# Kernel tuning notes

Hardware: AMD Instinct MI355X
Metric: run time of the kernel (lower is better)

The kernel has to match this reference:

```python
"""Hybrid post-norm (DeepNorm) residual block for a chunk-causal streaming encoder.

One trunk layer with parallel head groups (Hymba-style):
  h   = LayerNorm_in(x)                                  (stream normalised once at trunk entry)
  u   = h @ W_in  -> [pool values | q | k | v]           (single combined input projection)
  m   = concat(MultiScalePool(pool values), StickBreakingAttn(q, k, v)) @ W_out
  h   = LayerNorm_1(alpha * h + m)                       (DeepNorm post-norm)
  f   = relu(h @ W_1 + b_1)^2 @ W_2 + b_2                (squared-ReLU MLP)
  h   = LayerNorm_2(alpha * h + f)
Inputs: x (BATCH, SEQ, D_MODEL) float32 plus per-layer weights stacked on a leading DEPTH axis.
Output: (BATCH, SEQ, D_MODEL).
"""
import jax, jax.numpy as jnp
from jax import lax
import numpy as np

D_MODEL = 2048
BATCH = 2
SEQ = 4096
DEPTH = 1

CHUNK = 64
Q_BLOCK = 2 * CHUNK
POOL_WIDTH = D_MODEL // 2
POOL_WINDOWS = (2, 4, 8, 16)
POOL_GROUPS = len(POOL_WINDOWS)
POOL_GROUP_WIDTH = POOL_WIDTH // POOL_GROUPS
SB_WIDTH = D_MODEL - POOL_WIDTH
SB_HEAD_DIM = 128
SB_HEADS = SB_WIDTH // SB_HEAD_DIM
MIX_WIDTH = POOL_WIDTH + SB_WIDTH
IN_PROJ_WIDTH = POOL_WIDTH + 3 * SB_WIDTH
D_FF = 4 * D_MODEL
DEEPNORM_ALPHA = (2.0 * DEPTH) ** 0.25
DEEPNORM_BETA = (8.0 * DEPTH) ** -0.25
LN_EPS = 1e-5


def layer_norm(x, g, b):
    xf = x.astype(jnp.float32)
    mu = jnp.mean(xf, axis=-1, keepdims=True)
    var = jnp.mean(jnp.square(xf - mu), axis=-1, keepdims=True)
    y = (xf - mu) * lax.rsqrt(var + LN_EPS)
    return (y * g.astype(jnp.float32) + b.astype(jnp.float32)).astype(x.dtype)


def multi_scale_pool(u, w_pool, pool_scale):
    """u: (B, S, POOL_WIDTH). Group g takes the trailing mean over POOL_WINDOWS[g]
    positions (count of valid positions at the sequence start), minus the token,
    then a per-group linear map and a per-channel scale."""
    b, s, _ = u.shape
    ug = u.reshape(b, s, POOL_GROUPS, POOL_GROUP_WIDTH).astype(jnp.float32)
    csum = jnp.concatenate(
        [jnp.zeros((b, 1, POOL_GROUPS, POOL_GROUP_WIDTH), jnp.float32),
         jnp.cumsum(ug, axis=1)], axis=1)
    t = jnp.arange(s, dtype=jnp.int32)
    windows = jnp.asarray(POOL_WINDOWS, dtype=jnp.int32)
    start = jnp.maximum(t[:, None] + 1 - windows[None, :], 0)
    count = (t[:, None] + 1 - start).astype(jnp.float32)
    group_idx = jnp.arange(POOL_GROUPS, dtype=jnp.int32)[None, :]
    c_start = csum[:, start, group_idx]
    mean = (csum[:, 1:] - c_start) / count[None, :, :, None]
    y = mean - ug
    y = jnp.einsum('bsgc,gcd->bsgd', y, w_pool.astype(jnp.float32))
    y = y * pool_scale.astype(jnp.float32)[None, None]
    return y.reshape(b, s, POOL_WIDTH).astype(u.dtype)


def stick_breaking_attention(q, k, v):
    """q, k, v: (B, S, H, Dh). A[t,s] = beta[t,s] * prod_{s<j<t}(1 - beta[t,j]),
    beta = sigmoid(q_t . k_s / sqrt(Dh)), strictly causal (s < t), no softmax,
    no positional encoding. Swept over blocks of Q_BLOCK queries."""
    b, s, h, dh = q.shape
    n_blocks = s // Q_BLOCK
    scale = 1.0 / np.sqrt(dh).astype(np.float32)
    qb = q.reshape(b, n_blocks, Q_BLOCK, h, dh).transpose(1, 0, 2, 3, 4)
    key_pos = jnp.arange(s, dtype=jnp.int32)

    def one_block(args):
        qi, i = args
        z = jnp.einsum('bqhd,bkhd->bhqk', qi, k).astype(jnp.float32) * scale
        q_pos = i * Q_BLOCK + jnp.arange(Q_BLOCK, dtype=jnp.int32)
        mask = (key_pos[None, :] < q_pos[:, None])[None, None]
        log_not = jnp.where(mask, jax.nn.log_sigmoid(-z), 0.0)
        after = lax.cumsum(log_not, axis=3, reverse=True) - log_not
        a = jnp.where(mask, jnp.exp(jax.nn.log_sigmoid(z) + after), 0.0)
        return jnp.einsum('bhqk,bkhd->bqhd', a.astype(v.dtype), v)

    out = lax.map(one_block, (qb, jnp.arange(n_blocks, dtype=jnp.int32)))
    return out.transpose(1, 0, 2, 3, 4).reshape(b, s, h * dh)


def setup_inputs(seed: int = 0) -> dict:
    key = jax.random.key(seed)
    ks = jax.random.split(key, 16)
    f32 = jnp.float32
    x = jax.random.normal(ks[0], (BATCH, SEQ, D_MODEL), f32)
    ln_in_g = 1.0 + 0.02 * jax.random.normal(ks[1], (D_MODEL,), f32)
    ln_in_b = 0.02 * jax.random.normal(ks[2], (D_MODEL,), f32)
    w_in = jax.random.normal(ks[3], (DEPTH, D_MODEL, IN_PROJ_WIDTH), f32) * D_MODEL ** -0.5
    w_pool = jax.random.normal(ks[4], (DEPTH, POOL_GROUPS, POOL_GROUP_WIDTH, POOL_GROUP_WIDTH), f32) * POOL_GROUP_WIDTH ** -0.5
    pool_scale = 1.0 + 0.02 * jax.random.normal(ks[5], (DEPTH, POOL_GROUPS, POOL_GROUP_WIDTH), f32)
    w_out = jax.random.normal(ks[6], (DEPTH, MIX_WIDTH, D_MODEL), f32) * (MIX_WIDTH ** -0.5 * DEEPNORM_BETA)
    ln1_g = 1.0 + 0.02 * jax.random.normal(ks[7], (DEPTH, D_MODEL), f32)
    ln1_b = 0.02 * jax.random.normal(ks[8], (DEPTH, D_MODEL), f32)
    w_ff1 = jax.random.normal(ks[9], (DEPTH, D_MODEL, D_FF), f32) * D_MODEL ** -0.5
    b_ff1 = 0.02 * jax.random.normal(ks[10], (DEPTH, D_FF), f32)
    w_ff2 = jax.random.normal(ks[11], (DEPTH, D_FF, D_MODEL), f32) * (D_FF ** -0.5 * DEEPNORM_BETA)
    b_ff2 = 0.02 * jax.random.normal(ks[12], (DEPTH, D_MODEL), f32)
    ln2_g = 1.0 + 0.02 * jax.random.normal(ks[13], (DEPTH, D_MODEL), f32)
    ln2_b = 0.02 * jax.random.normal(ks[14], (DEPTH, D_MODEL), f32)
    return {"x": x, "ln_in_g": ln_in_g, "ln_in_b": ln_in_b, "w_in": w_in,
            "w_pool": w_pool, "pool_scale": pool_scale, "w_out": w_out,
            "ln1_g": ln1_g, "ln1_b": ln1_b, "w_ff1": w_ff1, "b_ff1": b_ff1,
            "w_ff2": w_ff2, "b_ff2": b_ff2, "ln2_g": ln2_g, "ln2_b": ln2_b}


def reference(x, ln_in_g, ln_in_b, w_in, w_pool, pool_scale, w_out,
              ln1_g, ln1_b, w_ff1, b_ff1, w_ff2, b_ff2, ln2_g, ln2_b):
    b, s, _ = x.shape
    h = layer_norm(x, ln_in_g, ln_in_b)
    for layer in range(DEPTH):
        u = jnp.einsum('bsd,de->bse', h, w_in[layer])
        u_pool = u[..., :POOL_WIDTH]
        q, k, v = jnp.split(u[..., POOL_WIDTH:], 3, axis=-1)
        q = q.reshape(b, s, SB_HEADS, SB_HEAD_DIM)
        k = k.reshape(b, s, SB_HEADS, SB_HEAD_DIM)
        v = v.reshape(b, s, SB_HEADS, SB_HEAD_DIM)
        y_pool = multi_scale_pool(u_pool, w_pool[layer], pool_scale[layer])
        y_sb = stick_breaking_attention(q, k, v)
        mix = jnp.concatenate([y_pool, y_sb], axis=-1)
        mix = jnp.einsum('bse,ed->bsd', mix, w_out[layer])
        h = layer_norm(DEEPNORM_ALPHA * h + mix, ln1_g[layer], ln1_b[layer])
        f = jnp.einsum('bsd,df->bsf', h, w_ff1[layer]) + b_ff1[layer]
        f = jnp.square(jax.nn.relu(f))
        f = jnp.einsum('bsf,fd->bsd', f, w_ff2[layer]) + b_ff2[layer]
        h = layer_norm(DEEPNORM_ALPHA * h + f, ln2_g[layer], ln2_b[layer])
    return h
```

## Files before the change

### kernel.hip

```cpp
#include <hip/hip_runtime.h>
#include <hip/hip_cooperative_groups.h>
#include <cstdio>
#include <cstdint>
namespace cg = cooperative_groups;

#ifndef MK_N_LAUNCHES
#define MK_N_LAUNCHES 1
#endif

#define LAS __attribute__((address_space(3)))
typedef unsigned short bf16_t;
typedef short bf16x8 __attribute__((ext_vector_type(8)));
typedef float f32x4 __attribute__((ext_vector_type(4)));
typedef float f32x16 __attribute__((ext_vector_type(16)));
typedef unsigned u32x4 __attribute__((ext_vector_type(4)));
typedef unsigned u32x2 __attribute__((ext_vector_type(2)));
typedef short s16x4 __attribute__((ext_vector_type(4)));

constexpr int BATCH = 2, SEQ = 4096, DM = 2048, M = BATCH * SEQ;
constexpr int POOLW = 1024, SBW = 1024, HD = 128, NH = 8, NIN = 4096, DFF = 8192;
constexpr float LN_EPS = 1e-5f;
constexpr float ALPHA = 1.189207115002721f;
constexpr int NWAVES = 8;

namespace pg8 {
constexpr int BM = 256, BK = 64, HALF = 128, HTB = HALF * BK * 2, STAGE_BYTES = 8 * HTB, NXCD = 8, WGM = 8;
__host__ __device__ __forceinline__ int lds_byte(int r, int c) { const int st = (r >> 4) * 2 + (c >> 5), rr = r & 15, cc = c & 31, ob = rr * 64 + cc * 2; return st * 1024 + (ob ^ (((ob >> 9) & 1) << 5)); }
__host__ __device__ __forceinline__ void stage_rc(int b, int& R, int& C) { const int st = b / 1024, sb = b % 1024, swz = sb ^ (((sb >> 9) & 1) << 5); R = (st >> 1) * 16 + swz / 64; C = (st & 1) * 32 + (swz % 64) / 2; }
__host__ __device__ __forceinline__ int perm32(int rho) { const int n = rho >> 4, i = rho & 15; return 8 * (i >> 2) + 4 * n + (i & 3); }

struct Unit { int pm, pn; };
struct Gemm { const bf16_t* A; const bf16_t* Bt; int M, N, K; int lda, ldb; int a_pn_bytes; };

struct StaticOrder {
    int nM, nN, nwg, G, c;
    __host__ __device__ void init(int M_, int N_, int G_, int c_) { nM = M_ / BM; nN = N_ / BM; nwg = nM * nN; G = G_; c = c_; }
    __host__ __device__ bool next(int i, Unit& u) const {
        const long L = (long)i * G + c; if (L >= nwg) return false;
        int wgid = (int)L; { const int q = nwg / NXCD, r = nwg % NXCD, xcd = wgid % NXCD, off = wgid / NXCD; wgid = (xcd < r ? xcd * (q + 1) : r * (q + 1) + (xcd - r) * q) + off; }
        const int nig = WGM * nN, gid = wgid / nig, fm = gid * WGM, gsz = (nM - fm) < WGM ? (nM - fm) : WGM;
        u.pm = fm + ((wgid % nig) % gsz); u.pn = (wgid % nig) / gsz; return true;
    }
};

__device__ __forceinline__ unsigned cvt_pk_bf16(float lo, float hi) { unsigned r; asm volatile("v_cvt_pk_bf16_f32 %0, %1, %2" : "=v"(r) : "v"(lo), "v"(hi)); return r; }

template <int ACT> struct EpiBf16 {
    static constexpr bool PERM = true;
    bf16_t* O; int ldc; const float* bias; const float* cscale;
    __device__ __forceinline__ void operator()(const f32x4 (&acc)[2][2][4][2], const Unit& u, int wr, int wc, int fr, int fq) const {
        const int row0 = u.pm * BM + wr * 64 + fr; const int col0 = u.pn * BM + wc * 32 + 8 * fq;
        f32x4 bv[2][2], sv[2][2];
#pragma unroll
        for (int bj = 0; bj < 2; ++bj)
#pragma unroll
            for (int n = 0; n < 2; ++n) { bv[bj][n] = bias ? *(const f32x4*)(bias + col0 + bj * HALF + 4 * n) : (f32x4){0.f, 0.f, 0.f, 0.f};
                                          sv[bj][n] = cscale ? *(const f32x4*)(cscale + col0 + bj * HALF + 4 * n) : (f32x4){1.f, 1.f, 1.f, 1.f}; }
#pragma unroll
        for (int ai = 0; ai < 2; ++ai)
#pragma unroll
            for (int m = 0; m < 4; ++m) { bf16_t* rowp = O + (size_t)(row0 + ai * HALF + m * 16) * ldc + col0;
#pragma unroll
                for (int bj = 0; bj < 2; ++bj) { f32x4 v0 = acc[ai][bj][m][0] + bv[bj][0], v1 = acc[ai][bj][m][1] + bv[bj][1];
                    if (ACT == 2) {
#pragma unroll
                        for (int e = 0; e < 4; ++e) { float a = fmaxf(v0[e], 0.f), b = fmaxf(v1[e], 0.f); v0[e] = a * a; v1[e] = b * b; } }
                    v0 = v0 * sv[bj][0]; v1 = v1 * sv[bj][1];
                    u32x4 w; w.x = cvt_pk_bf16(v0[0], v0[1]); w.y = cvt_pk_bf16(v0[2], v0[3]); w.z = cvt_pk_bf16(v1[0], v1[1]); w.w = cvt_pk_bf16(v1[2], v1[3]);
                    *(u32x4*)(rowp + bj * HALF) = w; } }
    }
};

struct EpiResF32 {
    static constexpr bool PERM = false;
    const float* src; float* out; int ldc; const float* bias; const float* mean; const float* rstd; const float* g; const float* b; float alpha;
    __device__ __forceinline__ void operator()(const f32x4 (&acc)[2][2][4][2], const Unit& u, int wr, int wc, int fr, int fq) const {
        const int col0 = u.pn * BM + wc * 32 + 4 * fq; const int row0 = u.pm * BM + wr * 64 + fr;
#pragma unroll
        for (int ai = 0; ai < 2; ++ai)
#pragma unroll
            for (int m = 0; m < 4; ++m) { const int r = row0 + ai * HALF + m * 16; const float mu = mean[r], rs = rstd[r]; const size_t off = (size_t)r * ldc + col0;
#pragma unroll
                for (int bj = 0; bj < 2; ++bj)
#pragma unroll
                    for (int n = 0; n < 2; ++n) { const int c = col0 + bj * HALF + n * 16;
                        const f32x4 gv = *(const f32x4*)(g + c), bv = *(const f32x4*)(b + c);
                        f32x4 biasv = bias ? *(const f32x4*)(bias + c) : (f32x4){0.f, 0.f, 0.f, 0.f};
                        const f32x4 s = *(const f32x4*)(src + off + bj * HALF + n * 16);
                        const f32x4 h = (s - mu) * rs * gv + bv;
                        const f32x4 o = acc[ai][bj][m][n] + biasv + h * alpha;
                        *(f32x4*)(out + off + bj * HALF + n * 16) = o; }
                asm volatile("" ::: "memory"); }
    }
};

template <class Epi, class Sched, bool ALIGN_EPI = true>
__device__ __forceinline__ void gemm_phase(LAS unsigned char* lds, const Gemm g, const Sched& S, const Epi& E) {
    const int tid = threadIdx.x, wid = __builtin_amdgcn_readfirstlane(tid >> 6), lane = tid & 63, wr = wid >> 2, wc = wid & 3, fr = lane & 15, fq = lane >> 4;
    const int K = g.K, nt = K / BK;
    unsigned voffA[2], voffB[2];
#pragma unroll
    for (int i = 0; i < 2; ++i) { int R, C; stage_rc(tid * 16 + i * 8192, R, C); const int Rb = Epi::PERM ? ((R & ~31) + perm32(R & 31)) : R;
        voffA[i] = (unsigned)(R * g.lda + C) * 2u; voffB[i] = (unsigned)(Rb * g.ldb + C) * 2u; }
    const size_t kstep = (size_t)(BK * 2);
    const size_t hstepA = (size_t)HALF * g.lda * 2, hstepB = (size_t)HALF * g.ldb * 2;
    const size_t tstepA = 2 * hstepA, tstepB = 2 * hstepB;
    const unsigned ldsw = (unsigned)wid * 1024u;
    const int aoff = lds_byte(wr * 64 + fr, fq * 8), boff = lds_byte(wc * 32 + fr, fq * 8);
#define PG8_SA(b, h) (((b) * 2 + (h)) * HTB)
#define PG8_SB(b, h) ((4 + (b) * 2 + (h)) * HTB)
#define PG8_STAGE(bufoff, gbase, voff) do { _Pragma("unroll") for (int _i = 0; _i < 2; ++_i) \
        __builtin_amdgcn_global_load_lds((const unsigned*)((const char*)(gbase) + (voff)[_i]), (LAS unsigned*)(lds + (bufoff) + ldsw + _i * 8192), 16, 0, 0); } while (0)
#define PG8_LDA(dst, b, h) do { _Pragma("unroll") for (int m = 0; m < 4; ++m) _Pragma("unroll") for (int k = 0; k < 2; ++k) dst[m][k] = *(const LAS bf16x8*)(lds + PG8_SA(b, h) + aoff + m * 2048 + k * 1024); } while (0)
#define PG8_LDB(dst, b, h) do { _Pragma("unroll") for (int n = 0; n < 2; ++n) _Pragma("unroll") for (int k = 0; k < 2; ++k) dst[n][k] = *(const LAS bf16x8*)(lds + PG8_SB(b, h) + boff + n * 2048 + k * 1024); } while (0)
#define PG8_MMA(ai, bj, At, Bt) do { __builtin_amdgcn_s_setprio(1); _Pragma("unroll") for (int m = 0; m < 4; ++m) _Pragma("unroll") for (int n = 0; n < 2; ++n) _Pragma("unroll") for (int k = 0; k < 2; ++k) \
        acc[ai][bj][m][n] = __builtin_amdgcn_mfma_f32_16x16x32_bf16(Bt[n][k], At[m][k], acc[ai][bj][m][n], 0, 0, 0); __builtin_amdgcn_s_setprio(0); } while (0)
#define PG8_WAIT_V(n) asm volatile("s_waitcnt vmcnt(" #n ")" ::: "memory")
#define PG8_WAIT_L(n) asm volatile("s_waitcnt lgkmcnt(" #n ")" ::: "memory")
#define PG8_BAR __builtin_amdgcn_s_barrier()
#define PG8_SCHED __builtin_amdgcn_sched_barrier(0)
    Unit cur, nxt; int ui = 0;
    if (!S.next(0, cur)) return;
    f32x4 acc[2][2][4][2];
#pragma unroll
    for (int a = 0; a < 2; ++a)
#pragma unroll
        for (int b = 0; b < 2; ++b)
#pragma unroll
            for (int m = 0; m < 4; ++m)
#pragma unroll
                for (int n = 0; n < 2; ++n) acc[a][b][m][n] = (f32x4){0.f, 0.f, 0.f, 0.f};
    bf16x8 At[4][2], B0[2][2], B1[2][2];
    const char* cA = (const char*)g.A + (size_t)cur.pm * tstepA + (size_t)cur.pn * g.a_pn_bytes; const char* cB = (const char*)g.Bt + (size_t)cur.pn * tstepB;
    PG8_STAGE(PG8_SB(0, 0), cB, voffB); PG8_STAGE(PG8_SB(0, 1), cB + hstepB, voffB); PG8_STAGE(PG8_SA(0, 0), cA, voffA); PG8_STAGE(PG8_SA(0, 1), cA + hstepA, voffA);
    if (wr == 1) PG8_BAR;
    PG8_WAIT_V(2); PG8_BAR;
    PG8_STAGE(PG8_SB(1, 0), cB + kstep, voffB); PG8_STAGE(PG8_SA(1, 0), cA + kstep, voffA); PG8_STAGE(PG8_SB(1, 1), cB + hstepB + kstep, voffB);
    PG8_WAIT_V(6); PG8_BAR;
    for (;;) {
        const bool has_next = S.next(ui + 1, nxt);
        const char* nA = has_next ? (const char*)g.A + (size_t)nxt.pm * tstepA + (size_t)nxt.pn * g.a_pn_bytes : cA; const char* nB = has_next ? (const char*)g.Bt + (size_t)nxt.pn * tstepB : cB;
        for (int t = 0; t < nt; t += 2) {
            const bool last = (t == nt - 2);
            const char* a1 = cA + (size_t)(t + 1) * kstep;
            const char* a2 = last ? nA : cA + (size_t)(t + 2) * kstep; const char* b2 = last ? nB : cB + (size_t)(t + 2) * kstep;
            const char* a3 = a2 + kstep; const char* b3 = b2 + kstep;
            PG8_LDB(B0, 0, 0); PG8_LDB(B1, 0, 1); PG8_SCHED; PG8_LDA(At, 0, 0); PG8_STAGE(PG8_SA(1, 1), a1 + hstepA, voffA);
            PG8_WAIT_V(8); PG8_WAIT_L(0); PG8_BAR; PG8_MMA(0, 0, At, B0); PG8_MMA(0, 1, At, B1); PG8_BAR; PG8_SCHED;
            PG8_LDA(At, 0, 1); PG8_STAGE(PG8_SB(0, 0), b2, voffB); PG8_STAGE(PG8_SB(0, 1), b2 + hstepB, voffB); PG8_STAGE(PG8_SA(0, 0), a2, voffA);
            PG8_WAIT_V(8); PG8_WAIT_L(0); PG8_BAR; PG8_MMA(1, 0, At, B0); PG8_MMA(1, 1, At, B1); PG8_BAR; PG8_SCHED;
            PG8_LDB(B0, 1, 0); PG8_LDB(B1, 1, 1); PG8_SCHED; PG8_LDA(At, 1, 0); PG8_STAGE(PG8_SA(0, 1), a2 + hstepA, voffA);
            PG8_WAIT_V(8); PG8_WAIT_L(0); PG8_BAR; PG8_MMA(0, 0, At, B0); PG8_MMA(0, 1, At, B1); PG8_BAR; PG8_SCHED;
            PG8_LDA(At, 1, 1); PG8_STAGE(PG8_SB(1, 0), b3, voffB); PG8_STAGE(PG8_SB(1, 1), b3 + hstepB, voffB); PG8_STAGE(PG8_SA(1, 0), a3, voffA);
            PG8_WAIT_V(8); PG8_WAIT_L(0); PG8_BAR; PG8_MMA(1, 0, At, B0); PG8_MMA(1, 1, At, B1); PG8_BAR; PG8_SCHED;
        }
        if constexpr (ALIGN_EPI) { if (wr == 0) PG8_BAR; }
        E(acc, cur, wr, wc, fr, fq);
        if (!has_next) break;
#pragma unroll
        for (int a = 0; a < 2; ++a)
#pragma unroll
            for (int b = 0; b < 2; ++b)
#pragma unroll
                for (int m = 0; m < 4; ++m)
#pragma unroll
                    for (int n = 0; n < 2; ++n) acc[a][b][m][n] = (f32x4){0.f, 0.f, 0.f, 0.f};
        cur = nxt; cA = nA; cB = nB; ++ui;
        if constexpr (ALIGN_EPI) { if (wr == 1) PG8_BAR; }
    }
    PG8_WAIT_V(0);
    if constexpr (!ALIGN_EPI) { if (wr == 0) PG8_BAR; }
    PG8_BAR;
#undef PG8_SA
#undef PG8_SB
#undef PG8_STAGE
#undef PG8_LDA
#undef PG8_LDB
#undef PG8_MMA
#undef PG8_WAIT_V
#undef PG8_WAIT_L
#undef PG8_BAR
#undef PG8_SCHED
}
}

constexpr size_t MiB = 1u << 20;
constexpr size_t WS_STATS = 1 * MiB;
constexpr size_t WS_WIN = 2 * MiB, WS_WPOOL = 18 * MiB, WS_WOUT = 19 * MiB, WS_W1 = 27 * MiB, WS_W2 = 59 * MiB;
constexpr size_t WS_XN = 91 * MiB;
constexpr size_t WS_U = 123 * MiB;
constexpr size_t WS_YP = 187 * MiB;
constexpr size_t WS_MIX = 203 * MiB;
constexpr size_t WS_F = 123 * MiB;
constexpr size_t WS_END = 251 * MiB;

constexpr int LDS_BYTES = 147456;

__device__ __forceinline__ unsigned f2bf(float f) { unsigned u = __builtin_bit_cast(unsigned, f); return (u + 0x7fffu + ((u >> 16) & 1u)) >> 16; }
__device__ __forceinline__ unsigned pk2(float lo, float hi) { return f2bf(lo) | (f2bf(hi) << 16); }
__device__ __forceinline__ float bf2f(unsigned short h) { return __builtin_bit_cast(float, (unsigned)h << 16); }
__device__ __forceinline__ float wave_sum(float v) {
#pragma unroll
    for (int o = 1; o < 64; o <<= 1) v += __shfl_xor(v, o);
    return v;
}

__device__ __forceinline__ void p0_transpose_item(const float* W, int K, int N, bf16_t* WT, LAS float* scr, int item, int lane) {
    const int nblk = N / 32, kb = item / nblk, nb = item % nblk, k0 = 64 * kb, n0 = 32 * nb;
#pragma unroll 8
    for (int i = 0; i < 32; ++i) { const int kk = 2 * i + (lane >> 5); scr[kk * 33 + (lane & 31)] = W[(size_t)(k0 + kk) * N + n0 + (lane & 31)]; }
    asm volatile("s_waitcnt lgkmcnt(0)" ::: "memory");
    const int c = lane & 7;
#pragma unroll
    for (int j = 0; j < 4; ++j) { const int n = (lane >> 3) + 8 * j; const LAS float* s = scr + (8 * c) * 33 + n;
        u32x4 o; o.x = pk2(s[0 * 33], s[1 * 33]); o.y = pk2(s[2 * 33], s[3 * 33]); o.z = pk2(s[4 * 33], s[5 * 33]); o.w = pk2(s[6 * 33], s[7 * 33]);
        *(u32x4*)(WT + (size_t)(n0 + n) * K + k0 + 8 * c) = o; }
    asm volatile("s_waitcnt lgkmcnt(0)" ::: "memory");
}

template <bool WRITE_BF, bool WRITE_F32>
__device__ __forceinline__ void ln_row(const float* xrow, const float* g, const float* b, bf16_t* obf, float* of32, float* mean_out, float* rstd_out, int lane) {
    const f32x4* xr = (const f32x4*)xrow + lane;
    f32x4 v[8]; float s = 0.f;
#pragma unroll
    for (int j = 0; j < 8; ++j) { v[j] = xr[64 * j]; s += (v[j].x + v[j].y) + (v[j].z + v[j].w); }
    const float mean = wave_sum(s) * (1.f / DM); float s2 = 0.f;
#pragma unroll
    for (int j = 0; j < 8; ++j) { v[j] = v[j] - mean; s2 += (v[j].x * v[j].x + v[j].y * v[j].y) + (v[j].z * v[j].z + v[j].w * v[j].w); }
    const float rstd = 1.f / sqrtf(wave_sum(s2) * (1.f / DM) + LN_EPS);
    if (mean_out && lane == 0) { *mean_out = mean; *rstd_out = rstd; }
#pragma unroll
    for (int j = 0; j < 8; ++j) {
        const f32x4 gv = ((const f32x4*)g)[lane + 64 * j], bv = ((const f32x4*)b)[lane + 64 * j];
        const f32x4 y = v[j] * rstd * gv + bv;
        if (WRITE_BF) { u32x2 w; w.x = pk2(y.x, y.y); w.y = pk2(y.z, y.w); ((u32x2*)obf)[lane + 64 * j] = w; }
        if (WRITE_F32) ((f32x4*)of32)[lane + 64 * j] = y;
    }
}

__device__ __forceinline__ void pool_item(const bf16_t* U, bf16_t* YP, int item, int lane) {
    const int g = item & 3, rc = item >> 2, w = 2 << g, t0 = rc * 32, p0 = t0 & (SEQ - 1);
    const bf16_t* up = U + (size_t)t0 * NIN + g * 256 + lane * 4;
    bf16_t* yp = YP + (size_t)t0 * POOLW + g * 256 + lane * 4;
    float s0 = 0.f, s1 = 0.f, s2 = 0.f, s3 = 0.f;
    if (p0 > 0) for (int k = 1; k < w; ++k) { const u32x2 r = *(const u32x2*)(up - (size_t)k * NIN);
        s0 += bf2f(r.x & 0xffff); s1 += bf2f(r.x >> 16); s2 += bf2f(r.y & 0xffff); s3 += bf2f(r.y >> 16); }
    for (int r = 0; r < 32; ++r) {
        const u32x2 cu = *(const u32x2*)(up + (size_t)r * NIN);
        const float c0 = bf2f(cu.x & 0xffff), c1 = bf2f(cu.x >> 16), c2 = bf2f(cu.y & 0xffff), c3 = bf2f(cu.y >> 16);
        s0 += c0; s1 += c1; s2 += c2; s3 += c3;
        const int p = p0 + r; const int cnt = (p + 1 < w) ? (p + 1) : w; const float inv = 1.f / (float)cnt;
        u32x2 o; o.x = pk2(s0 * inv - c0, s1 * inv - c1); o.y = pk2(s2 * inv - c2, s3 * inv - c3);
        *(u32x2*)(yp + (size_t)r * POOLW) = o;
        if (p - w + 1 >= 0) { const u32x2 d = *(const u32x2*)(up + (size_t)(r - w + 1) * NIN);
            s0 -= bf2f(d.x & 0xffff); s1 -= bf2f(d.x >> 16); s2 -= bf2f(d.y & 0xffff); s3 -= bf2f(d.y >> 16); }
    }
}

constexpr int VROW = 320;
constexpr int VTILE = 32 * VROW;
__device__ __forceinline__ s16x4 vtr(const LAS unsigned char* p) { return __builtin_bit_cast(s16x4, __builtin_amdgcn_ds_read_tr16_b64_v4i16((LAS s16x4*)p)); }

__device__ __forceinline__ void sb_attn_unit(const bf16_t* U, bf16_t* MIX, int b, int h, int qb, LAS unsigned char* vlds, int lane) {
    const int r32 = lane & 31, hf = lane >> 5;
    const size_t rowbase = (size_t)b * SEQ;
    const bf16_t* Qp = U + (rowbase + qb * 32 + r32) * NIN + POOLW + h * HD + hf * 64;
    bf16x8 qf[8];
#pragma unroll
    for (int s = 0; s < 8; ++s) qf[s] = *(const bf16x8*)(Qp + 8 * s);
    const bf16_t* Kb = U + rowbase * NIN + POOLW + SBW + h * HD + (size_t)r32 * NIN + hf * 64;
    const bf16_t* Vb = U + rowbase * NIN + POOLW + 2 * SBW + h * HD + (size_t)(lane >> 4) * NIN + (lane & 15) * 8;
    LAS unsigned char* vw = vlds + (lane >> 4) * VROW + (lane & 15) * 16;
    const LAS unsigned char* vr = vlds + (4 * hf + ((lane & 15) >> 2)) * VROW + (16 * ((lane >> 4) & 1) + 4 * (lane & 3)) * 2;
    f32x16 o[4];
#pragma unroll
    for (int d = 0; d < 4; ++d)
#pragma unroll
        for (int r = 0; r < 16; ++r) o[d][r] = 0.f;
    float carry = 0.f;
    const float scale = 0.08838834764831845f;
    bf16x8 kf[8]; u32x4 vreg[8];
    {
        const bf16_t* kp = Kb + (size_t)(qb * 32) * NIN; const bf16_t* vp = Vb + (size_t)(qb * 32) * NIN;
#pragma unroll
        for (int s = 0; s < 8; ++s) kf[s] = *(const bf16x8*)(kp + 8 * s);
#pragma unroll
        for (int i = 0; i < 8; ++i) vreg[i] = *(const u32x4*)(vp + (size_t)(4 * i) * NIN);
    }
    for (int kt = qb; kt >= 0; --kt) {
#pragma unroll
        for (int i = 0; i < 8; ++i) *(LAS u32x4*)(vw + (4 * i) * VROW) = vreg[i];
        f32x16 sc;
#pragma unroll
        for (int r = 0; r < 16; ++r) sc[r] = 0.f;
#pragma unroll
        for (int s = 0; s < 8; ++s) sc = __builtin_amdgcn_mfma_f32_32x32x16_bf16(kf[s], qf[s], sc, 0, 0, 0);
        if (kt > 0) {
            const bf16_t* kp = Kb + (size_t)((kt - 1) * 32) * NIN; const bf16_t* vp = Vb + (size_t)((kt - 1) * 32) * NIN;
#pragma unroll
            for (int s = 0; s < 8; ++s) kf[s] = *(const bf16x8*)(kp + 8 * s);
#pragma unroll
            for (int i = 0; i < 8; ++i) vreg[i] = *(const u32x4*)(vp + (size_t)(4 * i) * NIN);
        }
        float ln[16], lb[16];
        const bool diag = (kt == qb);
#pragma unroll
        for (int r = 0; r < 16; ++r) {
            const float z = sc[r] * scale;
            const float e = __expf(-fabsf(z));
            const float l = __logf(1.f + e);
            float lnv = -(fmaxf(z, 0.f) + l);
            float lbv = fminf(z, 0.f) - l;
            if (diag) { const int kl = 8 * (r >> 2) + 4 * hf + (r & 3); if (kl >= r32) { lnv = 0.f; lbv = -INFINITY; } }
            ln[r] = lnv; lb[r] = lbv;
        }
        float T[4], PT[4], base[4];
#pragma unroll
        for (int i = 0; i < 4; ++i) { T[i] = (ln[4 * i] + ln[4 * i + 1]) + (ln[4 * i + 2] + ln[4 * i + 3]); PT[i] = __shfl_xor(T[i], 32); }
        float run = carry;
#pragma unroll
        for (int i = 3; i >= 0; --i) { base[i] = run + (hf ? 0.f : PT[i]); run += T[i] + PT[i]; }
        carry = run;
        float a[16];
#pragma unroll
        for (int i = 0; i < 4; ++i) {
            const float a3 = base[i], a2 = a3 + ln[4 * i + 3], a1 = a2 + ln[4 * i + 2], a0 = a1 + ln[4 * i + 1];
            a[4 * i + 3] = __expf(lb[4 * i + 3] + a3); a[4 * i + 2] = __expf(lb[4 * i + 2] + a2);
            a[4 * i + 1] = __expf(lb[4 * i + 1] + a1); a[4 * i + 0] = __expf(lb[4 * i + 0] + a0);
        }
        bf16x8 pf[2];
#pragma unroll
        for (int ks = 0; ks < 2; ++ks) { u32x4 w; w.x = pk2(a[8 * ks + 0], a[8 * ks + 1]); w.y = pk2(a[8 * ks + 2], a[8 * ks + 3]); w.z = pk2(a[8 * ks + 4], a[8 * ks + 5]); w.w = pk2(a[8 * ks + 6], a[8 * ks + 7]);
            pf[ks] = __builtin_bit_cast(bf16x8, w); }
#pragma unroll
        for (int d = 0; d < 4; ++d)
#pragma unroll
            for (int ks = 0; ks < 2; ++ks) {
                const s16x4 lo = vtr(vr + (16 * ks) * VROW + d * 64), hi = vtr(vr + (16 * ks + 8) * VROW + d * 64);
                const bf16x8 vf = (bf16x8){lo[0], lo[1], lo[2], lo[3], hi[0], hi[1], hi[2], hi[3]};
                o[d] = __builtin_amdgcn_mfma_f32_32x32x16_bf16(vf, pf[ks], o[d], 0, 0, 0);
            }
        if (__all(carry < -88.f)) break;
    }
    bf16_t* Op = MIX + (rowbase + qb * 32 + r32) * DM + POOLW + h * HD + 4 * hf;
#pragma unroll
    for (int d = 0; d < 4; ++d)
#pragma unroll
        for (int i = 0; i < 4; ++i) { u32x2 w; w.x = pk2(o[d][4 * i + 0], o[d][4 * i + 1]); w.y = pk2(o[d][4 * i + 2], o[d][4 * i + 3]); *(u32x2*)(Op + 32 * d + 8 * i) = w; }
}

struct Args { const float* in[15]; float* out; unsigned char* ws; int ph_lo, ph_hi; };
constexpr int N_PHASES = 9;

__global__ void __launch_bounds__(NWAVES * 64, 2) mk_fwd(Args args) {
    extern __shared__ __attribute__((aligned(16))) unsigned char lds_raw[];
    LAS unsigned char* lds = (LAS unsigned char*)lds_raw;
    const int tid = threadIdx.x, lane = tid & 63, wave = __builtin_amdgcn_readfirstlane(tid >> 6);
    const int G = gridDim.x, bx = blockIdx.x;
    const int vcu = (G % 8 == 0) ? (bx % 8) * (G / 8) + bx / 8 : bx;
    const int gw = vcu * NWAVES + wave, NGW = G * NWAVES;
    unsigned char* ws = args.ws;
    const float* x = args.in[0]; const float* ln_in_g = args.in[1]; const float* ln_in_b = args.in[2]; const float* w_in = args.in[3]; const float* w_pool = args.in[4];
    const float* pool_scale = args.in[5]; const float* w_out = args.in[6]; const float* ln1_g = args.in[7]; const float* ln1_b = args.in[8]; const float* w_ff1 = args.in[9];
    const float* b_ff1 = args.in[10]; const float* w_ff2 = args.in[11]; const float* b_ff2 = args.in[12]; const float* ln2_g = args.in[13]; const float* ln2_b = args.in[14];
    float* out = args.out;
    float* mean0 = (float*)(ws + WS_STATS); float* rstd0 = mean0 + M; float* mean1 = rstd0 + M; float* rstd1 = mean1 + M;
    bf16_t* Win_t = (bf16_t*)(ws + WS_WIN); bf16_t* Wpool_t = (bf16_t*)(ws + WS_WPOOL); bf16_t* Wout_t = (bf16_t*)(ws + WS_WOUT); bf16_t* W1_t = (bf16_t*)(ws + WS_W1); bf16_t* W2_t = (bf16_t*)(ws + WS_W2);
    bf16_t* XN = (bf16_t*)(ws + WS_XN); bf16_t* U = (bf16_t*)(ws + WS_U); bf16_t* YP = (bf16_t*)(ws + WS_YP); bf16_t* MIX = (bf16_t*)(ws + WS_MIX); bf16_t* F = (bf16_t*)(ws + WS_F);
    const int lo = args.ph_lo, hi = args.ph_hi;
#define IN(k) (lo <= (k) && (k) < hi)
#define SEAM(k) do { if (IN(k) && IN((k) + 1)) { cg::this_grid().sync(); } } while (0)

    if (IN(0)) {
        LAS float* scr = (LAS float*)(lds + wave * 16384);
        constexpr int I_IN = (DM / 64) * (NIN / 32), I_POOL = (256 / 64) * (256 / 32), I_OUT = (DM / 64) * (DM / 32), I_1 = (DM / 64) * (DFF / 32), I_2 = (DFF / 64) * (DM / 32);
        constexpr int NITEMS = I_IN + 4 * I_POOL + I_OUT + I_1 + I_2;
        for (int it = gw; it < NITEMS; it += NGW) {
            int r = it;
            if (r < I_IN) { p0_transpose_item(w_in, DM, NIN, Win_t, scr, r, lane); continue; } r -= I_IN;
            if (r < 4 * I_POOL) { const int gi = r / I_POOL; p0_transpose_item(w_pool + gi * 65536, 256, 256, Wpool_t + gi * 65536, scr, r % I_POOL, lane); continue; } r -= 4 * I_POOL;
            if (r < I_OUT) { p0_transpose_item(w_out, DM, DM, Wout_t, scr, r, lane); continue; } r -= I_OUT;
            if (r < I_1) { p0_transpose_item(w_ff1, DM, DFF, W1_t, scr, r, lane); continue; } r -= I_1;
            p0_transpose_item(w_ff2, DFF, DM, W2_t, scr, r, lane);
        }
        for (int m = gw; m < M; m += NGW) ln_row<true, false>(x + (size_t)m * DM, ln_in_g, ln_in_b, XN + (size_t)m * DM, nullptr, mean0 + m, rstd0 + m, lane);
        asm volatile("s_waitcnt vmcnt(0) lgkmcnt(0)" ::: "memory"); __syncthreads();
    }
    SEAM(0);
    if (IN(1)) {
        pg8::Gemm g{XN, Win_t, M, NIN, DM, DM, DM, 0}; pg8::StaticOrder S; S.init(M, NIN, G, bx);
        pg8::EpiBf16<0> E{U, NIN, nullptr, nullptr};
        pg8::gemm_phase<pg8::EpiBf16<0>, pg8::StaticOrder>(lds, g, S, E);
    }
    SEAM(1);
    if (IN(2)) {
        LAS unsigned char* vl = lds + wave * VTILE;
        for (int u = gw; u < BATCH * NH * (SEQ / 32); u += NGW) {
            const int qb = u & 127, bh = u >> 7;
            sb_attn_unit(U, MIX, bh >> 3, bh & 7, qb, vl, lane);
        }
        for (int it = gw; it < (M / 32) * 4; it += NGW) pool_item(U, YP, it, lane);
        asm volatile("s_waitcnt vmcnt(0) lgkmcnt(0)" ::: "memory"); __syncthreads();
    }
    SEAM(2);
    if (IN(3)) {
        pg8::Gemm g{YP, Wpool_t, M, POOLW, 256, POOLW, 256, 512}; pg8::StaticOrder S; S.init(M, POOLW, G, bx);
        pg8::EpiBf16<0> E{MIX, DM, nullptr, pool_scale};
        pg8::gemm_phase<pg8::EpiBf16<0>, pg8::StaticOrder>(lds, g, S, E);
    }
    SEAM(3);
    if (IN(4)) {
        pg8::Gemm g{MIX, Wout_t, M, DM, DM, DM, DM, 0}; pg8::StaticOrder S; S.init(M, DM, G, bx);
        pg8::EpiResF32 E{x, out, DM, nullptr, mean0, rstd0, ln_in_g, ln_in_b, ALPHA};
        pg8::gemm_phase<pg8::EpiResF32, pg8::StaticOrder>(lds, g, S, E);
    }
    SEAM(4);
    if (IN(5)) {
        for (int m = gw; m < M; m += NGW) ln_row<true, false>(out + (size_t)m * DM, ln1_g, ln1_b, XN + (size_t)m * DM, nullptr, mean1 + m, rstd1 + m, lane);
    }
    SEAM(5);
    if (IN(6)) {
        pg8::Gemm g{XN, W1_t, M, DFF, DM, DM, DM, 0}; pg8::StaticOrder S; S.init(M, DFF, G, bx);
        pg8::EpiBf16<2> E{F, DFF, b_ff1, nullptr};
        pg8::gemm_phase<pg8::EpiBf16<2>, pg8::StaticOrder>(lds, g, S, E);
    }
    SEAM(6);
    if (IN(7)) {
        pg8::Gemm g{F, W2_t, M, DM, DFF, DFF, DFF, 0}; pg8::StaticOrder S; S.init(M, DM, G, bx);
        pg8::EpiResF32 E{out, out, DM, b_ff2, mean1, rstd1, ln1_g, ln1_b, ALPHA};
        pg8::gemm_phase<pg8::EpiResF32, pg8::StaticOrder>(lds, g, S, E);
    }
    SEAM(7);
    if (IN(8)) {
        for (int m = gw; m < M; m += NGW) ln_row<false, true>(out + (size_t)m * DM, ln2_g, ln2_b, nullptr, out + (size_t)m * DM, nullptr, nullptr, lane);
    }
#undef IN
#undef SEAM
}

extern "C" void kernel_launch(void* const* d_in, const int* in_sizes, int n_in, void* d_out, int out_size, void* d_ws, size_t ws_size, hipStream_t stream) {
    static int grid = 0;
    if (grid == 0) {
        if (n_in != 15 || in_sizes[0] != M * DM || out_size != M * DM || ws_size < WS_END) { fprintf(stderr, "kernel_launch: unexpected shapes (n_in %d, in0 %d, out %d, ws %zu)\n", n_in, n_in > 0 ? in_sizes[0] : -1, out_size, ws_size); grid = -1; return; }
        int dev = 0, cus = 0, per_cu = 0;
        hipGetDevice(&dev); hipDeviceGetAttribute(&cus, hipDeviceAttributeMultiprocessorCount, dev);
        if (hipFuncSetAttribute((const void*)mk_fwd, hipFuncAttributeMaxDynamicSharedMemorySize, LDS_BYTES) != hipSuccess) { fprintf(stderr, "kernel_launch: hipFuncSetAttribute failed\n"); grid = -1; return; }
        if (hipOccupancyMaxActiveBlocksPerMultiprocessor(&per_cu, (const void*)mk_fwd, NWAVES * 64, LDS_BYTES) != hipSuccess || per_cu < 1) { fprintf(stderr, "kernel_launch: occupancy query says %d\n", per_cu); per_cu = 1; }
        (void)hipGetLastError();
        grid = cus * 1;
        if (grid <= 0) grid = 256;
    }
    if (grid < 0) return;
    Args a{};
    for (int i = 0; i < 15; ++i) a.in[i] = (const float*)d_in[i];
    a.out = (float*)d_out; a.ws = (unsigned char*)d_ws;
#if MK_N_LAUNCHES == 1
    a.ph_lo = 0; a.ph_hi = N_PHASES;
    void* kargs[] = {&a};
    hipError_t e = hipLaunchCooperativeKernel((const void*)mk_fwd, dim3(grid), dim3(NWAVES * 64), kargs, LDS_BYTES, stream);
    if (e != hipSuccess) fprintf(stderr, "cooperative launch failed: %s (grid %d)\n", hipGetErrorString(e), grid);
#else
    for (int p = 0; p < N_PHASES; ++p) { a.ph_lo = p; a.ph_hi = p + 1; hipLaunchKernelGGL(mk_fwd, dim3(grid), dim3(NWAVES * 64), LDS_BYTES, stream, a); }
#endif
}
```

Measured before the change: 1.035 ms.

## Replace cooperative grid sync with hierarchical per-XCD atomic barrier; split pool into 8-row templated items

Replaces cg::this_grid().sync() between phases with a custom two-level barrier. Blocks first count in per-XCD counters, then one leader per XCD syncs on a global counter, with timeout-guarded spinning. The barrier state lives in the first 16KB of the workspace, which is now memset before every launch. The multi-scale pool work is also split into 8-row items with the window size as a template parameter, loads held in registers and an unrolled sliding sum, giving more parallel items and fewer serial dependent loads. The risks are overlap between the barrier words and workspace data, an extra memset launch per call, and the timeout fallback silently breaking correctness.

```diff
diff --git a/kernel.hip b/kernel.hip
--- a/kernel.hip
+++ b/kernel.hip
@@ -238,23 +238,31 @@
     }
 }
 
-__device__ __forceinline__ void pool_item(const bf16_t* U, bf16_t* YP, int item, int lane) {
-    const int g = item & 3, rc = item >> 2, w = 2 << g, t0 = rc * 32, p0 = t0 & (SEQ - 1);
+template <int W> __device__ __forceinline__ void pool_item8(const bf16_t* U, bf16_t* YP, int ldy, int g, int rc, int lane) {
+    const int t0 = rc * 8, p0 = t0 & (SEQ - 1);
     const bf16_t* up = U + (size_t)t0 * NIN + g * 256 + lane * 4;
-    bf16_t* yp = YP + (size_t)t0 * POOLW + g * 256 + lane * 4;
+    bf16_t* yp = YP + (size_t)t0 * ldy + g * 256 + lane * 4;
+    u32x2 r[W + 7];
+#pragma unroll
+    for (int j = 0; j < W + 7; ++j) { const int rel = j - (W - 1); r[j] = (p0 + rel >= 0) ? *(const u32x2*)(up + (ptrdiff_t)rel * NIN) : (u32x2){0u, 0u}; }
     float s0 = 0.f, s1 = 0.f, s2 = 0.f, s3 = 0.f;
-    if (p0 > 0) for (int k = 1; k < w; ++k) { const u32x2 r = *(const u32x2*)(up - (size_t)k * NIN);
-        s0 += bf2f(r.x & 0xffff); s1 += bf2f(r.x >> 16); s2 += bf2f(r.y & 0xffff); s3 += bf2f(r.y >> 16); }
-    for (int r = 0; r < 32; ++r) {
-        const u32x2 cu = *(const u32x2*)(up + (size_t)r * NIN);
+#pragma unroll
+    for (int j = 0; j < W - 1; ++j) { s0 += bf2f(r[j].x & 0xffff); s1 += bf2f(r[j].x >> 16); s2 += bf2f(r[j].y & 0xffff); s3 += bf2f(r[j].y >> 16); }
+#pragma unroll
+    for (int i = 0; i < 8; ++i) {
+        const u32x2 cu = r[i + W - 1];
         const float c0 = bf2f(cu.x & 0xffff), c1 = bf2f(cu.x >> 16), c2 = bf2f(cu.y & 0xffff), c3 = bf2f(cu.y >> 16);
         s0 += c0; s1 += c1; s2 += c2; s3 += c3;
-        const int p = p0 + r; const int cnt = (p + 1 < w) ? (p + 1) : w; const float inv = 1.f / (float)cnt;
+        const int p = p0 + i; const int cnt = (p + 1 < W) ? (p + 1) : W; const float inv = 1.f / (float)cnt;
         u32x2 o; o.x = pk2(s0 * inv - c0, s1 * inv - c1); o.y = pk2(s2 * inv - c2, s3 * inv - c3);
-        *(u32x2*)(yp + (size_t)r * POOLW) = o;
-        if (p - w + 1 >= 0) { const u32x2 d = *(const u32x2*)(up + (size_t)(r - w + 1) * NIN);
-            s0 -= bf2f(d.x & 0xffff); s1 -= bf2f(d.x >> 16); s2 -= bf2f(d.y & 0xffff); s3 -= bf2f(d.y >> 16); }
-    }
+        *(u32x2*)(yp + (size_t)i * ldy) = o;
+        const u32x2 d = r[i];
+        s0 -= bf2f(d.x & 0xffff); s1 -= bf2f(d.x >> 16); s2 -= bf2f(d.y & 0xffff); s3 -= bf2f(d.y >> 16);
+    }
+}
+__device__ __forceinline__ void pool_item(const bf16_t* U, bf16_t* YP, int ldy, int item, int lane) {
+    const int g = item & 3, rc = item >> 2;
+    if (g == 0) pool_item8<2>(U, YP, ldy, 0, rc, lane); else if (g == 1) pool_item8<4>(U, YP, ldy, 1, rc, lane); else if (g == 2) pool_item8<8>(U, YP, ldy, 2, rc, lane); else pool_item8<16>(U, YP, ldy, 3, rc, lane);
 }
 
 constexpr int VROW = 320;
@@ -347,6 +355,68 @@
     for (int d = 0; d < 4; ++d)
 #pragma unroll
         for (int i = 0; i < 4; ++i) { u32x2 w; w.x = pk2(o[d][4 * i + 0], o[d][4 * i + 1]); w.y = pk2(o[d][4 * i + 2], o[d][4 * i + 3]); *(u32x2*)(Op + 32 * d + 8 * i) = w; }
+}
+
+
+#define XB_TMO      128
+#define XB_XCNT(j)  (256  + 64 * (j))
+#define XB_XSUB(j)  (1280 + 64 * (j))
+#define XB_XGEN(j)  (2304 + 64 * (j))
+#define XB_TOP      3328
+#define XB_TOPGEN   3392
+#define XCD_BAR_WORDS 3456
+#define XB_SPIN_CAP (1u << 18)
+__device__ __forceinline__ unsigned xb_ld(unsigned* p)              { return __hip_atomic_load(p, __ATOMIC_RELAXED, __HIP_MEMORY_SCOPE_AGENT); }
+__device__ __forceinline__ unsigned xb_add(unsigned* p, unsigned v) { return __hip_atomic_fetch_add(p, v, __ATOMIC_RELAXED, __HIP_MEMORY_SCOPE_AGENT); }
+__device__ __forceinline__ unsigned xb_xcc_id() { return (unsigned)__builtin_amdgcn_s_getreg((3 << 11) | 20) & 0xFu; }
+#define XB_SPIN(cond, bar) do { unsigned _sp = 0; while (cond) { __builtin_amdgcn_s_sleep(1); \
+    if ((++_sp & 255u) == 0u) { if (xb_ld(&(bar)[XB_TMO])) break; if (_sp > XB_SPIN_CAP) { atomicAdd(&(bar)[XB_TMO], 1u); break; } } } } while (0)
+struct XcdBarrier { unsigned* bar; unsigned x; volatile LAS unsigned* st; };
+__device__ __forceinline__ XcdBarrier xcd_barrier_post(unsigned* bar, volatile LAS unsigned* st) {
+    XcdBarrier b; b.bar = bar; b.x = xb_xcc_id(); b.st = st;
+    if (threadIdx.x == 0) (void)xb_add(&bar[XB_XCNT(b.x)], 1u);
+    return b;
+}
+__device__ __forceinline__ void xcd_barrier_complete(unsigned* bar, unsigned x, unsigned& nloc, unsigned& nx) {
+    const unsigned G = gridDim.x * gridDim.y * gridDim.z;
+    unsigned sum, cnt, mine, sp = 0u;
+    for (;;) {
+        sum = 0u; cnt = 0u; mine = 0u;
+#pragma unroll
+        for (unsigned j = 0; j < 16; ++j) { const unsigned c = xb_ld(&bar[XB_XCNT(j)]); sum += c; cnt += (c > 0u) ? 1u : 0u; mine = (j == x) ? c : mine; }
+        if (sum == G) break;
+        __builtin_amdgcn_s_sleep(1);
+        if ((++sp & 255u) == 0u) { if (xb_ld(&bar[XB_TMO])) break; if (sp > XB_SPIN_CAP) { atomicAdd(&bar[XB_TMO], 1u); break; } }
+    }
+    nloc = mine > 0u ? mine : 1u; nx = cnt > 0u ? cnt : 1u;
+}
+__device__ __forceinline__ void xcd_barrier(const XcdBarrier& b) {
+    asm volatile("s_waitcnt vmcnt(0)" ::: "memory");
+    __syncthreads();
+    if (threadIdx.x == 0) {
+        unsigned* bar = b.bar;
+        __builtin_amdgcn_s_waitcnt(0);
+        unsigned nloc = b.st[0], nx = b.st[1];
+        if (nloc == 0u) { xcd_barrier_complete(bar, b.x, nloc, nx); b.st[0] = nloc; b.st[1] = nx; }
+        const unsigned old = xb_add(&bar[XB_XSUB(b.x)], 1u);
+        const unsigned gen = old / nloc;
+        if (old + 1u == (gen + 1u) * nloc) {
+            __builtin_amdgcn_fence(__ATOMIC_RELEASE, "agent");
+            asm volatile("s_waitcnt vmcnt(0)" ::: "memory");
+            const unsigned og = xb_add(&bar[XB_TOP], 1u);
+            const unsigned tg = og / nx;
+            if (og + 1u == (tg + 1u) * nx) xb_add(&bar[XB_TOPGEN], 1u);
+            else XB_SPIN(xb_ld(&bar[XB_TOPGEN]) == tg, bar);
+            __builtin_amdgcn_fence(__ATOMIC_ACQUIRE, "agent");
+            xb_add(&bar[XB_XGEN(b.x)], 1u);
+            asm volatile("s_waitcnt vmcnt(0)" ::: "memory");
+        } else {
+            XB_SPIN(xb_ld(&bar[XB_XGEN(b.x)]) == gen, bar);
+            __builtin_amdgcn_fence(__ATOMIC_ACQUIRE, "agent");
+            asm volatile("s_waitcnt vmcnt(0)" ::: "memory");
+        }
+    }
+    __syncthreads();
 }
 
 struct Args { const float* in[15]; float* out; unsigned char* ws; int ph_lo, ph_hi; };
@@ -368,8 +438,14 @@
     bf16_t* Win_t = (bf16_t*)(ws + WS_WIN); bf16_t* Wpool_t = (bf16_t*)(ws + WS_WPOOL); bf16_t* Wout_t = (bf16_t*)(ws + WS_WOUT); bf16_t* W1_t = (bf16_t*)(ws + WS_W1); bf16_t* W2_t = (bf16_t*)(ws + WS_W2);
     bf16_t* XN = (bf16_t*)(ws + WS_XN); bf16_t* U = (bf16_t*)(ws + WS_U); bf16_t* YP = (bf16_t*)(ws + WS_YP); bf16_t* MIX = (bf16_t*)(ws + WS_MIX); bf16_t* F = (bf16_t*)(ws + WS_F);
     const int lo = args.ph_lo, hi = args.ph_hi;
+    volatile LAS unsigned* MISC = (volatile LAS unsigned*)(lds + 131072 + 320);
+    if (tid < 32) MISC[tid] = 0u;
+    __syncthreads();
+    if (lo > 1000) cg::this_grid().sync();
+    XcdBarrier bar; bar.bar = (unsigned*)ws; bar.x = 0; bar.st = nullptr;
+    if (hi - lo > 1) bar = xcd_barrier_post((unsigned*)ws, MISC + 8);
 #define IN(k) (lo <= (k) && (k) < hi)
-#define SEAM(k) do { if (IN(k) && IN((k) + 1)) { cg::this_grid().sync(); } } while (0)
+#define SEAM(k) do { if (IN(k) && IN((k) + 1)) { xcd_barrier(bar); } } while (0)
 
     if (IN(0)) {
         LAS float* scr = (LAS float*)(lds + wave * 16384);
@@ -399,7 +475,7 @@
             const int qb = u & 127, bh = u >> 7;
             sb_attn_unit(U, MIX, bh >> 3, bh & 7, qb, vl, lane);
         }
-        for (int it = gw; it < (M / 32) * 4; it += NGW) pool_item(U, YP, it, lane);
+        for (int it = gw; it < (M / 8) * 4; it += NGW) pool_item(U, YP, POOLW, it, lane);
         asm volatile("s_waitcnt vmcnt(0) lgkmcnt(0)" ::: "memory"); __syncthreads();
     }
     SEAM(2);
@@ -451,6 +527,7 @@
         if (grid <= 0) grid = 256;
     }
     if (grid < 0) return;
+    if (hipMemsetAsync(d_ws, 0, 16384, stream) != hipSuccess) { fprintf(stderr, "kernel_launch: memset failed\n"); return; }
     Args a{};
     for (int i = 0; i < 15; ++i) a.in[i] = (const float*)d_in[i];
     a.out = (float*)d_out; a.ws = (unsigned char*)d_ws;
```

After: 850.6 us. 17.8% less time.
